# Performance work log

Measured on AMD Instinct MI355X. Metric: run time of the kernel, lower is better.

Reference implementation:

```python
"""Hybrid macaron decoder layer with parallel head groups (Hymba-style integration).

Per layer (pre-RMSNorm everywhere, residual stream shared by all sub-layers):
  x = x + 1/2 * SwiGLU_1(RMSNorm(x))                          # macaron half-step FFN (before mixing)
  h = RMSNorm(x)
  z = h @ W_in   (one combined projection; columns partitioned among head groups)
     -> [u_A | v_A]                 : chunked causal spatial-gating MLP groups (mixer A)
     -> [c_q | c_kv | k_rope]        : multi-head latent attention groups (mixer B)
  y = concat(RMSNorm_g(A(u_A, v_A)), RMSNorm_h(B(c_q, c_kv, k_rope))) @ W_out
  x = x + y
  x = x + 1/2 * SwiGLU_2(RMSNorm(x))                          # macaron half-step FFN (after mixing)

Inputs:  x (BATCH, SEQ, D_MODEL) float32, positions (BATCH, SEQ) int32, per-layer weights
         stacked along a leading DEPTH axis.
Output:  (BATCH, SEQ, D_MODEL) float32.
"""
import jax, jax.numpy as jnp
from jax import lax

D_MODEL = 2048
BATCH = 16
SEQ = 2048
DEPTH = 1

MIX_WIDTH = D_MODEL
GMLP_WIDTH = MIX_WIDTH // 2
GMLP_GROUP_DIM = 128
GMLP_GROUPS = GMLP_WIDTH // GMLP_GROUP_DIM
GMLP_CHUNK = 128
V_HEAD_DIM = 128
MLA_HEADS = (MIX_WIDTH - GMLP_WIDTH) // V_HEAD_DIM
QK_NOPE_DIM = 128
QK_ROPE_DIM = 64
QK_HEAD_DIM = QK_NOPE_DIM + QK_ROPE_DIM
Q_LORA_RANK = 512
KV_LORA_RANK = 512
ROPE_THETA = 10000.0
ATTN_BLOCK = 128
IN_COLS = 2 * GMLP_WIDTH + Q_LORA_RANK + KV_LORA_RANK + QK_ROPE_DIM
D_FF = 5504
EPS = 1e-6


def rmsnorm(x, g):
    """RMS normalisation over the last axis, statistics in float32."""
    x32 = x.astype(jnp.float32)
    y = x32 * lax.rsqrt(jnp.mean(x32 * x32, axis=-1, keepdims=True) + EPS)
    return (y * g.astype(jnp.float32)).astype(x.dtype)


def swiglu(x, w_gate, w_up, w_down):
    return (jax.nn.silu(x @ w_gate) * (x @ w_up)) @ w_down


def rope_tables(positions):
    """positions (B,S) int32 -> cos, sin of shape (B,S,1,QK_ROPE_DIM//2), float32."""
    half = QK_ROPE_DIM // 2
    inv_freq = 1.0 / (ROPE_THETA ** (jnp.arange(half, dtype=jnp.float32) / half))
    ang = positions.astype(jnp.float32)[..., None] * inv_freq
    return jnp.cos(ang)[:, :, None, :], jnp.sin(ang)[:, :, None, :]


def apply_rope(x, cos, sin):
    """Half-split rotary on x (B,S,H,QK_ROPE_DIM)."""
    x1, x2 = jnp.split(x.astype(jnp.float32), 2, axis=-1)
    return jnp.concatenate([x1 * cos - x2 * sin, x2 * cos + x1 * sin], axis=-1).astype(x.dtype)


def gmlp_mixer(z, v_norm_g, w_s, b_s):
    """Chunked causal spatial gating: u * (tril(W_s) v + b) inside each 128-position chunk.
    z: (B,S,2*GMLP_WIDTH); w_s: (G,T,T); b_s: (G,T). Returns (B,S,GMLP_WIDTH)."""
    B, S, _ = z.shape
    z = jax.nn.gelu(z, approximate=False)
    u, v = jnp.split(z, 2, axis=-1)
    v = rmsnorm(v, v_norm_g)
    n_chunks = S // GMLP_CHUNK
    v = v.reshape(B, n_chunks, GMLP_CHUNK, GMLP_GROUPS, GMLP_GROUP_DIM)
    w_causal = jnp.tril(w_s)
    mixed = jnp.einsum('gts,bcsgd->bctgd', w_causal, v) + b_s.T[None, None, :, :, None]
    return u * mixed.reshape(B, S, GMLP_WIDTH)


def mla_mixer(c_q, c_kv, k_rope, cos, sin, q_norm_g, w_q_up, kv_norm_g, w_kv_up,
              q_head_g, k_head_g):
    """Multi-head latent attention with decoupled rotary key and per-head QK RMS-norm.
    c_q (B,S,Q_LORA_RANK), c_kv (B,S,KV_LORA_RANK), k_rope (B,S,QK_ROPE_DIM).
    Returns (B,S,MLA_HEADS,V_HEAD_DIM)."""
    B, S, _ = c_q.shape
    q = (rmsnorm(c_q, q_norm_g) @ w_q_up).reshape(B, S, MLA_HEADS, QK_HEAD_DIM)
    kv = (rmsnorm(c_kv, kv_norm_g) @ w_kv_up).reshape(B, S, MLA_HEADS, QK_NOPE_DIM + V_HEAD_DIM)
    k_nope, v = jnp.split(kv, [QK_NOPE_DIM], axis=-1)
    k_r = jnp.broadcast_to(k_rope[:, :, None, :], (B, S, MLA_HEADS, QK_ROPE_DIM))
    k = jnp.concatenate([k_nope, k_r], axis=-1)
    q = rmsnorm(q, q_head_g)
    k = rmsnorm(k, k_head_g)
    q = jnp.concatenate([q[..., :QK_NOPE_DIM], apply_rope(q[..., QK_NOPE_DIM:], cos, sin)], axis=-1)
    k = jnp.concatenate([k[..., :QK_NOPE_DIM], apply_rope(k[..., QK_NOPE_DIM:], cos, sin)], axis=-1)
    scale = QK_HEAD_DIM ** -0.5
    outs = []
    for i in range(S // ATTN_BLOCK):
        q_blk = q[:, i * ATTN_BLOCK:(i + 1) * ATTN_BLOCK]
        kv_len = (i + 1) * ATTN_BLOCK
        s = jnp.einsum('bqhd,bkhd->bhqk', q_blk, k[:, :kv_len]).astype(jnp.float32) * scale
        q_pos = i * ATTN_BLOCK + jnp.arange(ATTN_BLOCK)
        mask = q_pos[:, None] >= jnp.arange(kv_len)[None, :]
        s = jnp.where(mask[None, None], s, jnp.float32(-1e30))
        p = jax.nn.softmax(s, axis=-1).astype(v.dtype)
        outs.append(jnp.einsum('bhqk,bkhd->bqhd', p, v[:, :kv_len]))
    return jnp.concatenate(outs, axis=1)


def setup_inputs(seed: int = 0) -> dict:
    key = jax.random.key(seed)
    ks = jax.random.split(key, 32)
    f32 = jnp.float32

    def normal(k, shape, scale):
        return jax.random.normal(k, shape, f32) * scale

    def gain(k, shape):
        return 1.0 + 0.05 * jax.random.normal(k, shape, f32)

    L = DEPTH
    x = jax.random.normal(ks[0], (BATCH, SEQ, D_MODEL), f32)
    offsets = jax.random.randint(ks[1], (BATCH, 1), 0, 4096, dtype=jnp.int32)
    positions = (offsets + jnp.arange(SEQ, dtype=jnp.int32)[None, :]).astype(jnp.int32)
    return {
        "x": x,
        "positions": positions,
        "ffn1_norm_g": gain(ks[2], (L, D_MODEL)),
        "ffn1_w_gate": normal(ks[3], (L, D_MODEL, D_FF), D_MODEL ** -0.5),
        "ffn1_w_up": normal(ks[4], (L, D_MODEL, D_FF), D_MODEL ** -0.5),
        "ffn1_w_down": normal(ks[5], (L, D_FF, D_MODEL), D_FF ** -0.5),
        "mix_norm_g": gain(ks[6], (L, D_MODEL)),
        "w_in": normal(ks[7], (L, D_MODEL, IN_COLS), D_MODEL ** -0.5),
        "gmlp_v_norm_g": gain(ks[8], (L, GMLP_WIDTH)),
        "gmlp_w_s": normal(ks[9], (L, GMLP_GROUPS, GMLP_CHUNK, GMLP_CHUNK), 0.5 * GMLP_CHUNK ** -0.5),
        "gmlp_b_s": 1.0 + 0.1 * jax.random.normal(ks[10], (L, GMLP_GROUPS, GMLP_CHUNK), f32),
        "mla_q_norm_g": gain(ks[11], (L, Q_LORA_RANK)),
        "mla_w_q_up": normal(ks[12], (L, Q_LORA_RANK, MLA_HEADS * QK_HEAD_DIM), Q_LORA_RANK ** -0.5),
        "mla_kv_norm_g": gain(ks[13], (L, KV_LORA_RANK)),
        "mla_w_kv_up": normal(ks[14], (L, KV_LORA_RANK, MLA_HEADS * (QK_NOPE_DIM + V_HEAD_DIM)), KV_LORA_RANK ** -0.5),
        "mla_q_head_g": gain(ks[15], (L, QK_HEAD_DIM)),
        "mla_k_head_g": gain(ks[16], (L, QK_HEAD_DIM)),
        "gmlp_out_g": gain(ks[17], (L, GMLP_GROUPS, GMLP_GROUP_DIM)),
        "mla_out_g": gain(ks[18], (L, MLA_HEADS, V_HEAD_DIM)),
        "w_out": normal(ks[19], (L, MIX_WIDTH, D_MODEL), MIX_WIDTH ** -0.5),
        "ffn2_norm_g": gain(ks[20], (L, D_MODEL)),
        "ffn2_w_gate": normal(ks[21], (L, D_MODEL, D_FF), D_MODEL ** -0.5),
        "ffn2_w_up": normal(ks[22], (L, D_MODEL, D_FF), D_MODEL ** -0.5),
        "ffn2_w_down": normal(ks[23], (L, D_FF, D_MODEL), D_FF ** -0.5),
    }


def reference(x, positions, ffn1_norm_g, ffn1_w_gate, ffn1_w_up, ffn1_w_down, mix_norm_g, w_in,
              gmlp_v_norm_g, gmlp_w_s, gmlp_b_s, mla_q_norm_g, mla_w_q_up, mla_kv_norm_g,
              mla_w_kv_up, mla_q_head_g, mla_k_head_g, gmlp_out_g, mla_out_g, w_out,
              ffn2_norm_g, ffn2_w_gate, ffn2_w_up, ffn2_w_down):
    B, S, _ = x.shape
    cos, sin = rope_tables(positions)
    split_pts = [2 * GMLP_WIDTH, 2 * GMLP_WIDTH + Q_LORA_RANK,
                 2 * GMLP_WIDTH + Q_LORA_RANK + KV_LORA_RANK]
    for l in range(DEPTH):
        x = x + 0.5 * swiglu(rmsnorm(x, ffn1_norm_g[l]), ffn1_w_gate[l], ffn1_w_up[l], ffn1_w_down[l])
        h = rmsnorm(x, mix_norm_g[l])
        z = h @ w_in[l]
        z_a, c_q, c_kv, k_rope = jnp.split(z, split_pts, axis=-1)
        y_a = gmlp_mixer(z_a, gmlp_v_norm_g[l], gmlp_w_s[l], gmlp_b_s[l])
        y_a = rmsnorm(y_a.reshape(B, S, GMLP_GROUPS, GMLP_GROUP_DIM), gmlp_out_g[l])
        y_b = mla_mixer(c_q, c_kv, k_rope, cos, sin, mla_q_norm_g[l], mla_w_q_up[l],
                        mla_kv_norm_g[l], mla_w_kv_up[l], mla_q_head_g[l], mla_k_head_g[l])
        y_b = rmsnorm(y_b, mla_out_g[l])
        y = jnp.concatenate([y_a.reshape(B, S, GMLP_WIDTH), y_b.reshape(B, S, MLA_HEADS * V_HEAD_DIM)], axis=-1)
        x = x + y @ w_out[l]
        x = x + 0.5 * swiglu(rmsnorm(x, ffn2_norm_g[l]), ffn2_w_gate[l], ffn2_w_up[l], ffn2_w_down[l])
    return x
```

## Files before the change

kernel.hip:

```cpp
#include <hip/hip_runtime.h>
#include <hip/hip_cooperative_groups.h>
#include <cstdio>
#include <cstdint>
namespace cg = cooperative_groups;

#ifndef MK_MULTI
#define MK_MULTI 0
#endif

constexpr int BATCH = 16, SEQ = 2048, DM = 2048, MTOK = BATCH * SEQ, DFF = 5504, NGU = 2 * DFF;
constexpr int ZLD = 3328;
constexpr int NH = 8, QKD = 192, VD = 128, QW = NH * QKD  ;
constexpr float EPS = 1e-6f;

namespace pg8 {
#define PG8_LAS __attribute__((address_space(3)))
typedef unsigned short bf16_t;
typedef short bf16x8 __attribute__((ext_vector_type(8)));
typedef float f32x4 __attribute__((ext_vector_type(4)));
typedef float f32x2 __attribute__((ext_vector_type(2)));
typedef unsigned u32x4 __attribute__((ext_vector_type(4)));
typedef unsigned u32x2 __attribute__((ext_vector_type(2)));
typedef __bf16 bf16x2_t __attribute__((ext_vector_type(2)));
constexpr int BM = 256, BK = 64, HALF = 128, HTB = HALF * BK * 2  , STAGE_BYTES = 8 * HTB, NXCD = 8, WGM = 8;
// ... 10 lines not shown
    __host__ __device__ void init(int M, int N, int G_, int c_) { nM = M / BM; nN = N / BM; nwg = nM * nN; G = G_; c = c_; }
    __host__ __device__ bool next(int i, Unit& u) const {
        const long L = (long)i * G + c; if (L >= nwg) return false;
        int wgid = (int)L; { const int q = nwg / NXCD, r = nwg % NXCD, xcd = wgid % NXCD, off = wgid / NXCD; wgid = (xcd < r ? xcd * (q + 1) : r * (q + 1) + (xcd - r) * q) + off; }
        const int nig = WGM * nN, gid = wgid / nig, fm = gid * WGM, gsz = (nM - fm) < WGM ? (nM - fm) : WGM;
        u.pm = fm + ((wgid % nig) % gsz); u.pn = (wgid % nig) / gsz; return true;
    }
};

__device__ __forceinline__ unsigned cvt_pk_bf16(float lo, float hi) { f32x2 v = {lo, hi}; bf16x2_t b = __builtin_convertvector(v, bf16x2_t); return __builtin_bit_cast(unsigned, b); }
__device__ __forceinline__ f32x2 gelu_pk(f32x2 v) {
    const f32x2 av = __builtin_elementwise_abs(v), d = av * 0.2316418882f + 1.0f;
    f32x2 t; t.x = __builtin_amdgcn_rcpf(d.x); t.y = __builtin_amdgcn_rcpf(d.y);
    f32x2 q = t * 0.5307027145f + (-0.7265760135f); q = q * t + 0.7107068705f; q = q * t + (-0.142248368f); q = q * t + 0.127414796f; q = q * t;
    const f32x2 s = (v * v) * (-0.72134752044f);
    f32x2 e; e.x = __builtin_amdgcn_exp2f(s.x); e.y = __builtin_amdgcn_exp2f(s.y);
    const f32x2 m = v * (q * e), r = v - m;
    f32x2 o; o.x = v.x < 0.f ? m.x : r.x; o.y = v.y < 0.f ? m.y : r.y; return o;
}
__device__ __forceinline__ f32x4 gelu4(f32x4 v) { f32x2 a = gelu_pk((f32x2){v[0], v[1]}), b = gelu_pk((f32x2){v[2], v[3]}); return (f32x4){a.x, a.y, b.x, b.y}; }
__device__ __forceinline__ float silu_mul(float g, float u) { return g * u * __builtin_amdgcn_rcpf(1.0f + __builtin_amdgcn_exp2f(-1.4426950408889634f * g)); }

struct Epi {
    int mode; bf16_t* O; int ldc; const float* base; float* out; float alpha; int gelu_tiles;
    __device__ __forceinline__ void operator()(const f32x4 (&acc)[2][2][4][2], const Unit& u, int wr, int wc, int fr, int fq) const {
        const int row0 = u.pm * BM + wr * 64 + fr;
        if (mode == 3) {
            const int col0 = u.pn * BM + wc * 32 + 4 * fq;
#pragma unroll
            for (int ai = 0; ai < 2; ++ai)
#pragma unroll
                for (int m = 0; m < 4; ++m) { const size_t off = (size_t)(row0 + ai * HALF + m * 16) * ldc + col0;
#pragma unroll
                    for (int bj = 0; bj < 2; ++bj)
#pragma unroll
                        for (int n = 0; n < 2; ++n) { const f32x4 bs = *(const f32x4*)(base + off + bj * HALF + n * 16); *(f32x4*)(out + off + bj * HALF + n * 16) = bs + acc[ai][bj][m][n] * alpha; }
                    if (m & 1) asm volatile("" ::: "memory"); }
        } else if (mode == 2) {
            const int col0 = u.pn * HALF + wc * 32 + 8 * fq;
#pragma unroll
            for (int ai = 0; ai < 2; ++ai)
#pragma unroll
                for (int m = 0; m < 4; ++m) { bf16_t* rowp = O + (size_t)(row0 + ai * HALF + m * 16) * ldc + col0;
                    const f32x4 g0 = acc[ai][0][m][0], g1 = acc[ai][0][m][1], u0 = acc[ai][1][m][0], u1 = acc[ai][1][m][1];
                    u32x4 w; w.x = cvt_pk_bf16(silu_mul(g0[0], u0[0]), silu_mul(g0[1], u0[1])); w.y = cvt_pk_bf16(silu_mul(g0[2], u0[2]), silu_mul(g0[3], u0[3]));
                    w.z = cvt_pk_bf16(silu_mul(g1[0], u1[0]), silu_mul(g1[1], u1[1])); w.w = cvt_pk_bf16(silu_mul(g1[2], u1[2]), silu_mul(g1[3], u1[3]));
                    *(u32x4*)rowp = w; }
        } else {
            const int col0 = u.pn * BM + wc * 32 + 8 * fq; const bool act = (mode == 1) && (u.pn < gelu_tiles);
#pragma unroll
            for (int ai = 0; ai < 2; ++ai)
#pragma unroll
                for (int m = 0; m < 4; ++m) { bf16_t* rowp = O + (size_t)(row0 + ai * HALF + m * 16) * ldc + col0;
#pragma unroll
                    for (int bj = 0; bj < 2; ++bj) { f32x4 v0 = acc[ai][bj][m][0], v1 = acc[ai][bj][m][1];
                        if (act) { v0 = gelu4(v0); v1 = gelu4(v1); }
                        u32x4 w; w.x = cvt_pk_bf16(v0[0], v0[1]); w.y = cvt_pk_bf16(v0[2], v0[3]); w.z = cvt_pk_bf16(v1[0], v1[1]); w.w = cvt_pk_bf16(v1[2], v1[3]);
                        *(u32x4*)(rowp + bj * HALF) = w; } }
        }
    }
};

__device__ __forceinline__ void gemm_phase(PG8_LAS unsigned char* lds, const Gemm g, const StaticOrder& S, const Epi& E, const int tid) {
    const int wid = __builtin_amdgcn_readfirstlane(tid >> 6), lane = tid & 63, wr = wid >> 2, wc = wid & 3, fr = lane & 15, fq = lane >> 4;
    const int K = g.K, nt = K / BK; const bool perm = (E.mode != 3);
    unsigned voffA[2], voffB[2];
#pragma unroll
    for (int i = 0; i < 2; ++i) { int R, C; stage_rc(tid * 16 + i * 8192, R, C); const int Rb = perm ? ((R & ~31) + perm32(R & 31)) : R;
        voffA[i] = (unsigned)(R * g.lda + C) * 2u; voffB[i] = (unsigned)(Rb * g.ldb + C) * 2u; }
    const size_t kstep = (size_t)(BK * 2);
    const size_t hstepA = (size_t)HALF * g.lda * 2, hstepB = (size_t)HALF * g.ldb * 2;
    const size_t tstepA = 2 * hstepA, tstepB = 2 * hstepB;
    const unsigned ldsw = (unsigned)wid * 1024u;
    const int aoff = lds_byte(wr * 64 + fr, fq * 8), boff = lds_byte(wc * 32 + fr, fq * 8);
#define PG8_SA(b, h) (((b) * 2 + (h)) * HTB)
#define PG8_SB(b, h) ((4 + (b) * 2 + (h)) * HTB)
#define PG8_STAGE(bufoff, gbase, voff) do { _Pragma("unroll") for (int _i = 0; _i < 2; ++_i) \
        __builtin_amdgcn_global_load_lds((const unsigned*)((const char*)(gbase) + (voff)[_i]), (PG8_LAS unsigned*)(lds + (bufoff) + ldsw + _i * 8192), 16, 0, 0); } while (0)
#define PG8_LDA(dst, b, h) do { _Pragma("unroll") for (int m = 0; m < 4; ++m) _Pragma("unroll") for (int k = 0; k < 2; ++k) dst[m][k] = *(const PG8_LAS bf16x8*)(lds + PG8_SA(b, h) + aoff + m * 2048 + k * 1024); } while (0)
#define PG8_LDB(dst, b, h) do { _Pragma("unroll") for (int n = 0; n < 2; ++n) _Pragma("unroll") for (int k = 0; k < 2; ++k) dst[n][k] = *(const PG8_LAS bf16x8*)(lds + PG8_SB(b, h) + boff + n * 2048 + k * 1024); } while (0)
#define PG8_MMA(ai, bj, At, Bt) do { __builtin_amdgcn_s_setprio(1); _Pragma("unroll") for (int m = 0; m < 4; ++m) _Pragma("unroll") for (int n = 0; n < 2; ++n) _Pragma("unroll") for (int k = 0; k < 2; ++k) \
        acc[ai][bj][m][n] = __builtin_amdgcn_mfma_f32_16x16x32_bf16(Bt[n][k], At[m][k], acc[ai][bj][m][n], 0, 0, 0); __builtin_amdgcn_s_setprio(0); } while (0)
// ... 63 lines not shown
#undef PG8_BAR
#undef PG8_SCHED
}
}

#define LAS __attribute__((address_space(3)))
typedef unsigned short bf16;
typedef float f32x4 __attribute__((ext_vector_type(4)));
typedef float f32x16 __attribute__((ext_vector_type(16)));
typedef short bf16x8 __attribute__((ext_vector_type(8)));
typedef unsigned u32x4 __attribute__((ext_vector_type(4)));
typedef unsigned u32x2 __attribute__((ext_vector_type(2)));
using pg8::cvt_pk_bf16;
__device__ __forceinline__ float bf_lo(unsigned u) { return __uint_as_float(u << 16); }
__device__ __forceinline__ float bf_hi(unsigned u) { return __uint_as_float(u & 0xffff0000u); }
__device__ __forceinline__ float wave_sum(float v) {
#pragma unroll
    for (int o = 1; o < 64; o <<= 1) v += __shfl_xor(v, o);
    return v;
}

constexpr size_t MiB = 1u << 20;
constexpr size_t WS_WGU1 = 2 * MiB, WS_WD1 = 46 * MiB, WS_WGU2 = 68 * MiB, WS_WD2 = 112 * MiB, WS_WIN = 134 * MiB, WS_WQ = 147 * MiB + MiB / 2, WS_WK = 149 * MiB, WS_WV = 150 * MiB, WS_WOUT = 151 * MiB;
constexpr size_t WS_XN = 160 * MiB;
constexpr size_t WS_Y = WS_XN;
constexpr size_t WS_H = 288 * MiB;
constexpr size_t WS_Z = 288 * MiB;
constexpr size_t WS_QRAW = 496 * MiB;
constexpr size_t WS_KRAW = 632 * MiB;
constexpr size_t WS_VT = 696 * MiB;
constexpr size_t WS_Q = 760 * MiB;
constexpr size_t WS_K = 856 * MiB;
constexpr size_t WS_END = 952 * MiB;
static_assert(WS_WGU1 + (size_t)NGU * DM * 2 <= WS_WD1 && WS_WD1 + (size_t)DM * DFF * 2 <= WS_WGU2 && WS_WGU2 + (size_t)NGU * DM * 2 <= WS_WD2 && WS_WD2 + (size_t)DM * DFF * 2 <= WS_WIN, "ws map 1");
static_assert(WS_WIN + (size_t)ZLD * DM * 2 <= WS_WQ && WS_WQ + (size_t)QW * 512 * 2 <= WS_WK && WS_WK + 1024 * 512 * 2 <= WS_WV && WS_WV + 1024 * 512 * 2 <= WS_WOUT && WS_WOUT + (size_t)DM * DM * 2 <= WS_XN, "ws map 2");
static_assert(WS_XN + (size_t)MTOK * DM * 2 <= WS_H && WS_H + (size_t)MTOK * DFF * 2 <= WS_KRAW && WS_Z + (size_t)MTOK * ZLD * 2 <= WS_QRAW && WS_QRAW + (size_t)MTOK * QW * 2 <= WS_KRAW, "ws map 3");
static_assert(WS_KRAW + (size_t)MTOK * 1024 * 2 <= WS_VT && WS_VT + (size_t)MTOK * 1024 * 2 <= WS_Q && WS_Q + (size_t)MTOK * QW * 2 <= WS_K && WS_K + (size_t)MTOK * QW * 2 <= WS_END, "ws map 4");

__device__ __forceinline__ unsigned f2bf(float f) { unsigned u = __builtin_bit_cast(unsigned, f); return (u + 0x7fffu + ((u >> 16) & 1u)) >> 16; }
__device__ __forceinline__ unsigned pk2(float lo, float hi) { return f2bf(lo) | (f2bf(hi) << 16); }
__device__ __forceinline__ void transpose_item(const float* W, int N, bf16* dst  , int K, int k0, int n0, LAS float* scr, int lane) {
#pragma unroll 8
    for (int i = 0; i < 32; ++i) { const int kk = 2 * i + (lane >> 5); scr[kk * 33 + (lane & 31)] = W[(size_t)(k0 + kk) * N + n0 + (lane & 31)]; }
    asm volatile("s_waitcnt lgkmcnt(0)" ::: "memory");
    const int c = lane & 7;
#pragma unroll
    for (int j = 0; j < 4; ++j) { const int n = (lane >> 3) + 8 * j; const LAS float* s = scr + (8 * c) * 33 + n;
        u32x4 o; o.x = pk2(s[0 * 33], s[1 * 33]); o.y = pk2(s[2 * 33], s[3 * 33]); o.z = pk2(s[4 * 33], s[5 * 33]); o.w = pk2(s[6 * 33], s[7 * 33]);
        *(u32x4*)(dst + (size_t)n * K + k0 + 8 * c) = o; }
    asm volatile("s_waitcnt lgkmcnt(0)" ::: "memory");
}
__device__ __forceinline__ void rms_row_to_bf16(const float* xrow, const float* g, bf16* orow, int lane) {
    const f32x4* xr = (const f32x4*)xrow + lane; const f32x4* gr = (const f32x4*)g + lane;
    f32x4 v[8]; float s = 0.f;
#pragma unroll
    for (int j = 0; j < 8; ++j) { v[j] = xr[64 * j]; s += (v[j].x * v[j].x + v[j].y * v[j].y) + (v[j].z * v[j].z + v[j].w * v[j].w); }
    const float r = 1.0f / sqrtf(wave_sum(s) * (1.0f / DM) + EPS);
    u32x2* o8 = (u32x2*)orow + lane;
#pragma unroll
    for (int j = 0; j < 8; ++j) { const f32x4 gg = gr[64 * j]; u32x2 w; w.x = cvt_pk_bf16(v[j].x * r * gg.x, v[j].y * r * gg.y); w.y = cvt_pk_bf16(v[j].z * r * gg.z, v[j].w * r * gg.w); o8[64 * j] = w; }
}

__device__ __forceinline__ void p0_weights(LAS unsigned char* lds, unsigned char* ws, const float* wg1, const float* wu1, const float* wd1, const float* wg2, const float* wu2, const float* wd2,
                                           const float* win, const float* wq, const float* wkv, const float* wout, int gw, int NGW, int wave, int lane) {
    LAS float* scr = (LAS float*)(lds + wave * 8448);
    constexpr int I_F = (DM / 64) * (DFF / 32);
    constexpr int I_IN = (DM / 64) * (3136 / 32), I_Q = (512 / 64) * (QW / 32), I_KV = (512 / 64) * (2048 / 32), I_O = (DM / 64) * (DM / 32);
    constexpr int NITEMS = 6 * I_F + I_IN + I_Q + I_KV + I_O;
    for (int it = gw; it < NITEMS; it += NGW) {
        int r = it;
        if (r < 6 * I_F) {
            const int which = r / I_F; r -= which * I_F; const int ffn = which / 3, kind = which % 3;
            if (kind < 2) { const float* W = wg1; if (which == 1) W = wu1; if (which == 3) W = wg2; if (which == 4) W = wu2; bf16* D = (bf16*)(ws + (ffn ? WS_WGU2 : WS_WGU1));
                const int nblk = DFF / 32, kb = r / nblk, nb = r % nblk, n0 = nb * 32; const int drow = (n0 / 128) * 256 + (n0 % 128) + kind * 128;
                transpose_item(W, DFF, D + (size_t)drow * DM, DM, kb * 64, n0, scr, lane); }
            else { const float* W = wd1; if (ffn) W = wd2; bf16* D = (bf16*)(ws + (ffn ? WS_WD2 : WS_WD1));
                const int nblk = DM / 32, kb = r / nblk, nb = r % nblk, n0 = nb * 32;
                transpose_item(W, DM, D + (size_t)n0 * DFF, DFF, kb * 64, n0, scr, lane); }
            continue;
        }
        r -= 6 * I_F;
        if (r < I_IN) { const int nblk = 3136 / 32, kb = r / nblk, nb = r % nblk, n0 = nb * 32; transpose_item(win, 3136, (bf16*)(ws + WS_WIN) + (size_t)n0 * DM, DM, kb * 64, n0, scr, lane); continue; }
        r -= I_IN;
        if (r < I_Q) { const int nblk = QW / 32, kb = r / nblk, nb = r % nblk, n0 = nb * 32; transpose_item(wq, QW, (bf16*)(ws + WS_WQ) + (size_t)n0 * 512, 512, kb * 64, n0, scr, lane); continue; }
        r -= I_Q;
        if (r < I_KV) { const int nblk = 2048 / 32, kb = r / nblk, nb = r % nblk, n0 = nb * 32; const int h = n0 >> 8, c = n0 & 255;
            bf16* D = (c < 128) ? (bf16*)(ws + WS_WK) + (size_t)(h * 128 + c) * 512 : (bf16*)(ws + WS_WV) + (size_t)(h * 128 + c - 128) * 512;
            transpose_item(wkv, 2048, D, 512, kb * 64, n0, scr, lane); continue; }
        r -= I_KV;
        { const int nblk = DM / 32, kb = r / nblk, nb = r % nblk, n0 = nb * 32; transpose_item(wout, DM, (bf16*)(ws + WS_WOUT) + (size_t)n0 * DM, DM, kb * 64, n0, scr, lane); }
    }
    { u32x4* z = (u32x4*)((bf16*)(ws + WS_WIN) + (size_t)3136 * DM); const int n16 = (ZLD - 3136) * DM * 2 / 16;
      for (int i = gw * 64 + lane; i < n16; i += NGW * 64) z[i] = (u32x4){0u, 0u, 0u, 0u}; }
}

__device__ __forceinline__ void znorm_seg16(bf16* p, const float* g, float invn, int lane, int nvec  ) {
    u32x4 a[2]; float s = 0.f;
#pragma unroll
    for (int j = 0; j < 2; ++j) if (j < nvec) { a[j] = *(const u32x4*)(p + j * 512 + lane * 8);
#pragma unroll
        for (int k = 0; k < 4; ++k) { const float lo = bf_lo(a[j][k]), hi = bf_hi(a[j][k]); s += lo * lo + hi * hi; } }
    const float r = 1.0f / sqrtf(wave_sum(s) * invn + EPS);
#pragma unroll
    for (int j = 0; j < 2; ++j) if (j < nvec) { const f32x4 g0 = *(const f32x4*)(g + j * 512 + lane * 8), g1 = *(const f32x4*)(g + j * 512 + lane * 8 + 4); u32x4 w;
        w.x = cvt_pk_bf16(bf_lo(a[j].x) * r * g0.x, bf_hi(a[j].x) * r * g0.y); w.y = cvt_pk_bf16(bf_lo(a[j].y) * r * g0.z, bf_hi(a[j].y) * r * g0.w);
        w.z = cvt_pk_bf16(bf_lo(a[j].z) * r * g1.x, bf_hi(a[j].z) * r * g1.y); w.w = cvt_pk_bf16(bf_lo(a[j].w) * r * g1.z, bf_hi(a[j].w) * r * g1.w);
        *(u32x4*)(p + j * 512 + lane * 8) = w; }
}

__device__ const double ROPE_REV[32] = {0.15915494309189535, 0.11934937021124886, 0.08949940160889101, 0.06711508300522726, 0.050329212104487035, 0.03774158471741977, 0.0283021958306234, 0.02122365276477766,
    0.015915494309189534, 0.011934937021124886, 0.008949940160889102, 0.006711508300522725, 0.005032921210448704, 0.003774158471741977, 0.00283021958306234, 0.0021223652764777662,
    0.0015915494309189536, 0.0011934937021124885, 0.0008949940160889102, 0.0006711508300522726, 0.0005032921210448703, 0.00037741584717419774, 0.00028302195830623395, 0.0002122365276477766,
    0.00015915494309189535, 0.00011934937021124886, 8.949940160889102e-05, 6.711508300522725e-05, 5.0329212104487035e-05, 3.774158471741978e-05, 2.8302195830623396e-05, 2.122365276477766e-05};
constexpr float QSCALE = 0.07216878364870322f * 1.4426950408889634f;
// ... 131 lines not shown
        __syncthreads();
    }
    const float l = l_run + __shfl_xor(l_run, 32), inv = 1.0f / l;
    float ss = 0.f;
#pragma unroll
    for (int d = 0; d < 4; ++d)
#pragma unroll
        for (int r = 0; r < 16; ++r) { o[d][r] *= inv; ss += o[d][r] * o[d][r]; }
    ss += __shfl_xor(ss, 32);
    const float rn = 1.0f / sqrtf(ss * (1.0f / VD) + EPS);
    bf16* yp = Y + (tok0 + qrow) * DM + 1024 + h * VD + 4 * hi; const float* gp = gout + h * VD + 4 * hi;
#pragma unroll
    for (int d = 0; d < 4; ++d)
#pragma unroll
        for (int r4 = 0; r4 < 4; ++r4) { const f32x4 g = *(const f32x4*)(gp + 32 * d + 8 * r4); u32x2 w;
            w.x = cvt_pk_bf16(o[d][4 * r4] * rn * g.x, o[d][4 * r4 + 1] * rn * g.y); w.y = cvt_pk_bf16(o[d][4 * r4 + 2] * rn * g.z, o[d][4 * r4 + 3] * rn * g.w);
            *(u32x2*)(yp + 32 * d + 8 * r4) = w; }
}
}

namespace gm {
constexpr int WP = 272;
constexpr int WBYTES = 128 * WP;
__device__ __forceinline__ void gmlp_phase(LAS unsigned char* lds, const bf16* Z, const float* w_s, const float* b_s, const float* gout, bf16* Y, int vcu, int G, const int tid) {
    const int lane = tid & 63, l16 = lane & 15, q4 = lane >> 4; const int wid = __builtin_amdgcn_readfirstlane(tid >> 6);
    int gcur = -1;
    for (int un = vcu; un < 2048; un += G) {
        const int g = un & 7, bc = un >> 3;
        const size_t tok0 = (size_t)bc * 128;
        __syncthreads();
        if (g != gcur) {
            gcur = g;
#pragma unroll
            for (int i = 0; i < 8; ++i) { const int p = tid + 512 * i, t = p >> 5, s = (p & 31) * 4; const f32x4 w = *(const f32x4*)(w_s + (size_t)g * 16384 + t * 128 + s);
                u32x2 o; o.x = cvt_pk_bf16(s <= t ? w.x : 0.f, s + 1 <= t ? w.y : 0.f); o.y = cvt_pk_bf16(s + 2 <= t ? w.z : 0.f, s + 3 <= t ? w.w : 0.f);
                *(LAS u32x2*)(lds + t * WP + s * 2) = o; }
        }
#pragma unroll
        for (int i = 0; i < 4; ++i) { const int p = tid + 512 * i, s = p >> 4, seg = p & 15; const u32x4 v = *(const u32x4*)(Z + (tok0 + s) * ZLD + 1024 + g * 128 + seg * 8);
            LAS unsigned short* dst = (LAS unsigned short*)(lds + WBYTES + (seg * 8) * WP + s * 2);
#pragma unroll
            for (int k = 0; k < 4; ++k) { dst[(2 * k) * (WP / 2)] = (unsigned short)(v[k] & 0xffffu); dst[(2 * k + 1) * (WP / 2)] = (unsigned short)(v[k] >> 16); } }
        __syncthreads();
        pg8::f32x4 acc[8];
#pragma unroll
        for (int d = 0; d < 8; ++d) acc[d] = (pg8::f32x4){0.f, 0.f, 0.f, 0.f};
        const int nsb = (wid >> 1) + 1;
        for (int sb = 0; sb < nsb; ++sb) {
            const bf16x8 wf = *(const LAS bf16x8*)(lds + (16 * wid + l16) * WP + sb * 64 + q4 * 16);
#pragma unroll
            for (int d = 0; d < 8; ++d) { const bf16x8 vf = *(const LAS bf16x8*)(lds + WBYTES + (16 * d + l16) * WP + sb * 64 + q4 * 16); acc[d] = __builtin_amdgcn_mfma_f32_16x16x32_bf16(vf, wf, acc[d], 0, 0, 0); }
        }
        const int t = 16 * wid + l16; const float bs = b_s[g * 128 + t];
        const bf16* up = Z + (tok0 + t) * ZLD + g * 128 + 4 * q4;
        float ss = 0.f;
#pragma unroll
        for (int d = 0; d < 8; ++d) { const u32x2 uu = *(const u32x2*)(up + 16 * d);
            acc[d][0] = bf_lo(uu.x) * (acc[d][0] + bs); acc[d][1] = bf_hi(uu.x) * (acc[d][1] + bs); acc[d][2] = bf_lo(uu.y) * (acc[d][2] + bs); acc[d][3] = bf_hi(uu.y) * (acc[d][3] + bs);
            ss += (acc[d][0] * acc[d][0] + acc[d][1] * acc[d][1]) + (acc[d][2] * acc[d][2] + acc[d][3] * acc[d][3]); }
        ss += __shfl_xor(ss, 16); ss += __shfl_xor(ss, 32);
        const float rn = 1.0f / sqrtf(ss * (1.0f / 128.0f) + EPS);
        bf16* yp = Y + (tok0 + t) * DM + g * 128 + 4 * q4; const float* gp = gout + g * 128 + 4 * q4;
#pragma unroll
        for (int d = 0; d < 8; ++d) { const f32x4 gg = *(const f32x4*)(gp + 16 * d); u32x2 w; w.x = cvt_pk_bf16(acc[d][0] * rn * gg.x, acc[d][1] * rn * gg.y); w.y = cvt_pk_bf16(acc[d][2] * rn * gg.z, acc[d][3] * rn * gg.w);
            *(u32x2*)(yp + 16 * d) = w; }
    }
}
}

constexpr int LDS_BYTES = 147456;
constexpr int NPHASE = 13;
struct Args { const float* in[24]; float* out; unsigned char* ws; int ph_lo, ph_hi; };

__global__ void __launch_bounds__(512, 2) fwd_megakernel(Args a) {
    extern __shared__ __attribute__((aligned(16))) unsigned char lds_raw[];
    LAS unsigned char* lds = (LAS unsigned char*)lds_raw;
    cg::grid_group grid = cg::this_grid();
    const int G = gridDim.x, bx = blockIdx.x; const int vcu = (G % 8 == 0) ? (bx % 8) * (G / 8) + bx / 8 : bx;
    const int NGW = G * 8;
    for (int ph = a.ph_lo; ph < a.ph_hi; ++ph) {
    int tid = threadIdx.x; asm volatile("" : "+v"(tid));
    unsigned char* ws = a.ws; asm volatile("" : "+s"(ws)); float* out = a.out; asm volatile("" : "+s"(out));
    const int lane = tid & 63, wave = __builtin_amdgcn_readfirstlane(tid >> 6), gw = vcu * 8 + wave;
    bf16* XN = (bf16*)(ws + WS_XN); bf16* Yb = (bf16*)(ws + WS_Y); bf16* H = (bf16*)(ws + WS_H); bf16* Z = (bf16*)(ws + WS_Z);
    bf16* QRAW = (bf16*)(ws + WS_QRAW); bf16* KRAW = (bf16*)(ws + WS_KRAW); bf16* VT = (bf16*)(ws + WS_VT); bf16* Qb = (bf16*)(ws + WS_Q); bf16* Kb = (bf16*)(ws + WS_K);
        const bool is_gemm = (ph == 1 || ph == 2 || ph == 4 || ph == 6 || ph == 9 || ph == 11 || ph == 12);
        if (is_gemm) {
            const int nsub = (ph == 6) ? 3 : 1;
            for (int sub = 0; sub < nsub; ++sub) {
                pg8::Gemm g; pg8::Epi E; E.mode = 0; E.O = nullptr; E.ldc = 0; E.base = nullptr; E.out = nullptr; E.alpha = 0.f; E.gelu_tiles = 0;
                if (ph == 1 || ph == 11) { g = pg8::Gemm{XN, (const bf16*)(ws + (ph == 1 ? WS_WGU1 : WS_WGU2)), MTOK, NGU, DM, DM, DM}; E.mode = 2; E.O = H; E.ldc = DFF; }
                else if (ph == 2 || ph == 12) { g = pg8::Gemm{H, (const bf16*)(ws + (ph == 2 ? WS_WD1 : WS_WD2)), MTOK, DM, DFF, DFF, DFF}; E.mode = 3; E.base = (ph == 2) ? a.in[0] : out; E.out = out; E.ldc = DM; E.alpha = 0.5f; }
                else if (ph == 4) { g = pg8::Gemm{XN, (const bf16*)(ws + WS_WIN), MTOK, ZLD, DM, DM, DM}; E.mode = 1; E.O = Z; E.ldc = ZLD; E.gelu_tiles = 8; }
                else if (ph == 9) { g = pg8::Gemm{Yb, (const bf16*)(ws + WS_WOUT), MTOK, DM, DM, DM, DM}; E.mode = 3; E.base = out; E.out = out; E.ldc = DM; E.alpha = 1.0f; }
                else if (sub == 0) { g = pg8::Gemm{Z + 2048, (const bf16*)(ws + WS_WQ), MTOK, QW, 512, ZLD, 512}; E.O = QRAW; E.ldc = QW; }
                else if (sub == 1) { g = pg8::Gemm{Z + 2560, (const bf16*)(ws + WS_WK), MTOK, 1024, 512, ZLD, 512}; E.O = KRAW; E.ldc = 1024; }
                else { g = pg8::Gemm{(const bf16*)(ws + WS_WV), Z + 2560, 1024, MTOK, 512, 512, ZLD}; E.O = VT; E.ldc = MTOK; }
                pg8::StaticOrder S; S.init(g.M, g.N, G, bx);
#ifndef NO_GEMM
                pg8::gemm_phase(lds, g, S, E, tid);
#endif
            }
#ifndef NO_GM
            if (ph == 6) gm::gmlp_phase(lds, Z, a.in[9], a.in[10], a.in[17], Yb, vcu, G, tid);
#endif
        } else if (ph == 0) {
            p0_weights(lds, ws, a.in[3], a.in[4], a.in[5], a.in[21], a.in[22], a.in[23], a.in[7], a.in[12], a.in[14], a.in[19], gw, NGW, wave, lane);
            for (int m = gw; m < MTOK; m += NGW) rms_row_to_bf16(a.in[0] + (size_t)m * DM, a.in[2], XN + (size_t)m * DM, lane);
        } else if (ph == 3 || ph == 10) {
            const float* gsel = (ph == 3) ? a.in[6] : a.in[20];
            for (int m = gw; m < MTOK; m += NGW) rms_row_to_bf16(out + (size_t)m * DM, gsel, XN + (size_t)m * DM, lane);
        } else if (ph == 5) {
            for (int m = gw; m < MTOK; m += NGW) { bf16* zr = Z + (size_t)m * ZLD;
                znorm_seg16(zr + 1024, a.in[8], 1.0f / 1024.0f, lane, 2); znorm_seg16(zr + 2048, a.in[11], 1.0f / 512.0f, lane, 1); znorm_seg16(zr + 2560, a.in[13], 1.0f / 512.0f, lane, 1); }
        } else if (ph == 7) {
            for (int m = gw; m < MTOK; m += NGW) qk_token(m, (const int*)a.in[1], QRAW, KRAW, Z, a.in[15], a.in[16], Qb, Kb, lane);
        } else if (ph == 8) {
            for (int v = vcu; v < 256; v += G) { const int bh = v >> 1, s0 = (v & 1) * 2;
#pragma unroll 1
                for (int i = 0; i < 4; ++i) { const int qb = (i == 0) ? 7 - s0 : (i == 1) ? s0 : (i == 2) ? 6 - s0 : s0 + 1;
#ifndef NO_ATT
                    att::attn_unit(lds, Qb, Kb, VT, Yb, a.in[18], bh >> 3, bh & 7, qb, tid);
#endif
                } }
        }
        if (ph + 1 < a.ph_hi) grid.sync();
    }
}

extern "C" void kernel_launch(void* const* d_in, const int* in_sizes, int n_in, void* d_out, int out_size, void* d_ws, size_t ws_size, hipStream_t stream) {
    static int grid = 0;
    if (grid == 0) {
        if (n_in != 24 || out_size != MTOK * DM || ws_size < WS_END) { fprintf(stderr, "kernel_launch: unexpected problem (n_in %d, out %d, ws %zu); nothing launched\n", n_in, out_size, ws_size); grid = -1; return; }
        int dev = 0, cus = 0, per_cu = 0;
        if (hipGetDevice(&dev) != hipSuccess || hipDeviceGetAttribute(&cus, hipDeviceAttributeMultiprocessorCount, dev) != hipSuccess) { grid = -1; return; }
        if (hipFuncSetAttribute((const void*)fwd_megakernel, hipFuncAttributeMaxDynamicSharedMemorySize, LDS_BYTES) != hipSuccess) { fprintf(stderr, "kernel_launch: hipFuncSetAttribute failed\n"); grid = -1; return; }
        if (hipOccupancyMaxActiveBlocksPerMultiprocessor(&per_cu, (const void*)fwd_megakernel, 512, LDS_BYTES) != hipSuccess || per_cu < 1) { fprintf(stderr, "kernel_launch: occupancy query says %d\n", per_cu); per_cu = 1; }
        (void)hipGetLastError();
        grid = cus * per_cu;
        if (grid % 8 != 0 || grid > 2048) grid = cus;
    }
    if (grid < 0) return;
    Args a{};
    for (int i = 0; i < 24; ++i) a.in[i] = (const float*)d_in[i];
    a.out = (float*)d_out; a.ws = (unsigned char*)d_ws;
#if MK_MULTI
    for (int ph = 0; ph < NPHASE; ++ph) { a.ph_lo = ph; a.ph_hi = ph + 1; hipLaunchKernelGGL(fwd_megakernel, dim3(grid), dim3(512), LDS_BYTES, stream, a); }
#else
    a.ph_lo = 0; a.ph_hi = NPHASE;
// ... 6 lines not shown
```

Before: 5.708 ms.

## Fold RMSNorm gains into weights and fuse row statistics into GEMM epilogues

Removes three standalone normalization phases (pre-mixer RMSNorm, pre-FFN2 RMSNorm, and the z-segment norms) by folding the gain vectors into the transposed weights during weight prep. The per-row sum of squares is accumulated with atomics inside the residual and projection GEMM epilogues, and the rsqrt scaling is applied in the consuming GEMM epilogues or the gMLP load. Each removed phase also removes a grid-wide sync and a full pass over activations. In exchange the epilogues carry extra atomics and scaling work, the rsqrt scaling is applied to the accumulator after the bf16 matmul rather than before quantization (a rounding change), and a zeroed stats buffer is added. Debug macros FORCE_MODE and DUP_MASK are also added.

Measured after the change: 5.591 ms. 1.02x faster.

```diff
diff --git a/kernel.hip b/kernel.hip
--- a/kernel.hip
+++ b/kernel.hip
@@ -56,42 +56,66 @@
 __device__ __forceinline__ float silu_mul(float g, float u) { return g * u * __builtin_amdgcn_rcpf(1.0f + __builtin_amdgcn_exp2f(-1.4426950408889634f * g)); }
 
 struct Epi {
-    int mode; bf16_t* O; int ldc; const float* base; float* out; float alpha; int gelu_tiles;
+    int mode; bf16_t* O; int ldc; const float* base; float* out; float alpha; const float* rs; float rs_invn; bf16_t* xb; float* ss_out;
     __device__ __forceinline__ void operator()(const f32x4 (&acc)[2][2][4][2], const Unit& u, int wr, int wc, int fr, int fq) const {
         const int row0 = u.pm * BM + wr * 64 + fr;
+#ifdef FORCE_MODE
+        const int mode = FORCE_MODE;
+#endif
         if (mode == 3) {
             const int col0 = u.pn * BM + wc * 32 + 4 * fq;
 #pragma unroll
             for (int ai = 0; ai < 2; ++ai)
 #pragma unroll
-                for (int m = 0; m < 4; ++m) { const size_t off = (size_t)(row0 + ai * HALF + m * 16) * ldc + col0;
+                for (int m = 0; m < 4; ++m) { const int row = row0 + ai * HALF + m * 16; const size_t off = (size_t)row * ldc + col0; float ssr = 0.f;
 #pragma unroll
                     for (int bj = 0; bj < 2; ++bj)
 #pragma unroll
-                        for (int n = 0; n < 2; ++n) { const f32x4 bs = *(const f32x4*)(base + off + bj * HALF + n * 16); *(f32x4*)(out + off + bj * HALF + n * 16) = bs + acc[ai][bj][m][n] * alpha; }
+                        for (int n = 0; n < 2; ++n) { const f32x4 bs = *(const f32x4*)(base + off + bj * HALF + n * 16); const f32x4 o = bs + acc[ai][bj][m][n] * alpha; *(f32x4*)(out + off + bj * HALF + n * 16) = o;
+                            if (xb) { ssr += (o[0] * o[0] + o[1] * o[1]) + (o[2] * o[2] + o[3] * o[3]); u32x2 w; w.x = cvt_pk_bf16(o[0], o[1]); w.y = cvt_pk_bf16(o[2], o[3]); *(u32x2*)(xb + off + bj * HALF + n * 16) = w; } }
+                    if (xb) { ssr += __shfl_xor(ssr, 16); ssr += __shfl_xor(ssr, 32); if (fq == 0) atomicAdd(ss_out + row, ssr); }
                     if (m & 1) asm volatile("" ::: "memory"); }
-        } else if (mode == 2) {
-            const int col0 = u.pn * HALF + wc * 32 + 8 * fq;
-#pragma unroll
-            for (int ai = 0; ai < 2; ++ai)
-#pragma unroll
-                for (int m = 0; m < 4; ++m) { bf16_t* rowp = O + (size_t)(row0 + ai * HALF + m * 16) * ldc + col0;
-                    const f32x4 g0 = acc[ai][0][m][0], g1 = acc[ai][0][m][1], u0 = acc[ai][1][m][0], u1 = acc[ai][1][m][1];
+            return;
+        }
+        f32x4 cs[2][2];
+#pragma unroll
+        for (int bj = 0; bj < 2; ++bj)
+#pragma unroll
+            for (int n = 0; n < 2; ++n) cs[bj][n] = (f32x4){1.f, 1.f, 1.f, 1.f};
+        if (mode == 4) {
+            const int c0 = u.pn * BM + wc * 32 + 8 * fq;
+#pragma unroll
+            for (int bj = 0; bj < 2; ++bj)
+#pragma unroll
+                for (int n = 0; n < 2; ++n) { const f32x4 s = *(const f32x4*)(rs + c0 + bj * HALF + 4 * n);
+#pragma unroll
+                    for (int i = 0; i < 4; ++i) cs[bj][n][i] = __builtin_amdgcn_rsqf(s[i] * rs_invn + 1e-6f); }
+        }
+        const bool rowscale = (rs != nullptr) && (mode != 4);
+        const bool act = (mode == 1) && (u.pn < 8), stat = (mode == 1) && (u.pn >= 4) && (u.pn < 12);
+        float* ssp = ss_out + (u.pn < 8 ? 0 : (u.pn < 10 ? 32768 : 65536));
+        const int col0 = (mode == 2 ? u.pn * HALF : u.pn * BM) + wc * 32 + 8 * fq;
+#pragma unroll
+        for (int ai = 0; ai < 2; ++ai)
+#pragma unroll
+            for (int m = 0; m < 4; ++m) { const int row = row0 + ai * HALF + m * 16; bf16_t* rowp = O + (size_t)row * ldc + col0;
+                float r = 1.0f; if (rowscale) r = __builtin_amdgcn_rsqf(rs[row] * rs_invn + 1e-6f);
+                if (mode == 2) {
+                    const f32x4 g0 = acc[ai][0][m][0] * r, g1 = acc[ai][0][m][1] * r, u0 = acc[ai][1][m][0] * r, u1 = acc[ai][1][m][1] * r;
                     u32x4 w; w.x = cvt_pk_bf16(silu_mul(g0[0], u0[0]), silu_mul(g0[1], u0[1])); w.y = cvt_pk_bf16(silu_mul(g0[2], u0[2]), silu_mul(g0[3], u0[3]));
                     w.z = cvt_pk_bf16(silu_mul(g1[0], u1[0]), silu_mul(g1[1], u1[1])); w.w = cvt_pk_bf16(silu_mul(g1[2], u1[2]), silu_mul(g1[3], u1[3]));
-                    *(u32x4*)rowp = w; }
-        } else {
-            const int col0 = u.pn * BM + wc * 32 + 8 * fq; const bool act = (mode == 1) && (u.pn < gelu_tiles);
-#pragma unroll
-            for (int ai = 0; ai < 2; ++ai)
-#pragma unroll
-                for (int m = 0; m < 4; ++m) { bf16_t* rowp = O + (size_t)(row0 + ai * HALF + m * 16) * ldc + col0;
-#pragma unroll
-                    for (int bj = 0; bj < 2; ++bj) { f32x4 v0 = acc[ai][bj][m][0], v1 = acc[ai][bj][m][1];
+                    *(u32x4*)rowp = w;
+                } else {
+                    float ssr = 0.f;
+#pragma unroll
+                    for (int bj = 0; bj < 2; ++bj) { f32x4 v0 = acc[ai][bj][m][0] * cs[bj][0] * r, v1 = acc[ai][bj][m][1] * cs[bj][1] * r;
                         if (act) { v0 = gelu4(v0); v1 = gelu4(v1); }
+                        ssr += (v0[0] * v0[0] + v0[1] * v0[1]) + (v0[2] * v0[2] + v0[3] * v0[3]) + (v1[0] * v1[0] + v1[1] * v1[1]) + (v1[2] * v1[2] + v1[3] * v1[3]);
                         u32x4 w; w.x = cvt_pk_bf16(v0[0], v0[1]); w.y = cvt_pk_bf16(v0[2], v0[3]); w.z = cvt_pk_bf16(v1[0], v1[1]); w.w = cvt_pk_bf16(v1[2], v1[3]);
-                        *(u32x4*)(rowp + bj * HALF) = w; } }
-        }
+                        *(u32x4*)(rowp + bj * HALF) = w; }
+                    if (stat) { ssr += __shfl_xor(ssr, 16); ssr += __shfl_xor(ssr, 32); if (fq == 0) atomicAdd(ssp + row, ssr); }
+                }
+            }
     }
 };
 
@@ -201,6 +225,8 @@
 
 constexpr size_t MiB = 1u << 20;
 constexpr size_t WS_WGU1 = 2 * MiB, WS_WD1 = 46 * MiB, WS_WGU2 = 68 * MiB, WS_WD2 = 112 * MiB, WS_WIN = 134 * MiB, WS_WQ = 147 * MiB + MiB / 2, WS_WK = 149 * MiB, WS_WV = 150 * MiB, WS_WOUT = 151 * MiB;
+constexpr size_t WS_SS = 0;
+constexpr size_t WS_XB2 = 632 * MiB;
 constexpr size_t WS_XN = 160 * MiB;
 constexpr size_t WS_Y = WS_XN;
 constexpr size_t WS_H = 288 * MiB;
@@ -218,9 +244,16 @@
 
 __device__ __forceinline__ unsigned f2bf(float f) { unsigned u = __builtin_bit_cast(unsigned, f); return (u + 0x7fffu + ((u >> 16) & 1u)) >> 16; }
 __device__ __forceinline__ unsigned pk2(float lo, float hi) { return f2bf(lo) | (f2bf(hi) << 16); }
-__device__ __forceinline__ void transpose_item(const float* W, int N, bf16* dst  , int K, int k0, int n0, LAS float* scr, int lane) {
-#pragma unroll 8
-    for (int i = 0; i < 32; ++i) { const int kk = 2 * i + (lane >> 5); scr[kk * 33 + (lane & 31)] = W[(size_t)(k0 + kk) * N + n0 + (lane & 31)]; }
+__device__ __forceinline__ void transpose_item(const float* W, int N, bf16* dst  , int K, int k0, int n0, LAS float* scr, int lane, const float* gk  ) {
+    float wv[32];
+#pragma unroll
+    for (int i = 0; i < 32; ++i) { const int kk = 2 * i + (lane >> 5); wv[i] = W[(size_t)(k0 + kk) * N + n0 + (lane & 31)]; }
+    if (gk) {
+#pragma unroll
+        for (int i = 0; i < 32; ++i) wv[i] *= gk[k0 + 2 * i + (lane >> 5)];
+    }
+#pragma unroll
+    for (int i = 0; i < 32; ++i) { const int kk = 2 * i + (lane >> 5); scr[kk * 33 + (lane & 31)] = wv[i]; }
     asm volatile("s_waitcnt lgkmcnt(0)" ::: "memory");
     const int c = lane & 7;
 #pragma unroll
@@ -241,7 +274,7 @@
 }
 
 __device__ __forceinline__ void p0_weights(LAS unsigned char* lds, unsigned char* ws, const float* wg1, const float* wu1, const float* wd1, const float* wg2, const float* wu2, const float* wd2,
-                                           const float* win, const float* wq, const float* wkv, const float* wout, int gw, int NGW, int wave, int lane) {
+                                           const float* win, const float* wq, const float* wkv, const float* wout, const float* g_mix, const float* g_ffn2, const float* g_q, const float* g_kv, int gw, int NGW, int wave, int lane) {
     LAS float* scr = (LAS float*)(lds + wave * 8448);
     constexpr int I_F = (DM / 64) * (DFF / 32);
     constexpr int I_IN = (DM / 64) * (3136 / 32), I_Q = (512 / 64) * (QW / 32), I_KV = (512 / 64) * (2048 / 32), I_O = (DM / 64) * (DM / 32);
@@ -252,23 +285,24 @@
             const int which = r / I_F; r -= which * I_F; const int ffn = which / 3, kind = which % 3;
             if (kind < 2) { const float* W = wg1; if (which == 1) W = wu1; if (which == 3) W = wg2; if (which == 4) W = wu2; bf16* D = (bf16*)(ws + (ffn ? WS_WGU2 : WS_WGU1));
                 const int nblk = DFF / 32, kb = r / nblk, nb = r % nblk, n0 = nb * 32; const int drow = (n0 / 128) * 256 + (n0 % 128) + kind * 128;
-                transpose_item(W, DFF, D + (size_t)drow * DM, DM, kb * 64, n0, scr, lane); }
+                transpose_item(W, DFF, D + (size_t)drow * DM, DM, kb * 64, n0, scr, lane, ffn ? g_ffn2 : nullptr); }
             else { const float* W = wd1; if (ffn) W = wd2; bf16* D = (bf16*)(ws + (ffn ? WS_WD2 : WS_WD1));
                 const int nblk = DM / 32, kb = r / nblk, nb = r % nblk, n0 = nb * 32;
-                transpose_item(W, DM, D + (size_t)n0 * DFF, DFF, kb * 64, n0, scr, lane); }
+                transpose_item(W, DM, D + (size_t)n0 * DFF, DFF, kb * 64, n0, scr, lane, nullptr); }
             continue;
         }
         r -= 6 * I_F;
-        if (r < I_IN) { const int nblk = 3136 / 32, kb = r / nblk, nb = r % nblk, n0 = nb * 32; transpose_item(win, 3136, (bf16*)(ws + WS_WIN) + (size_t)n0 * DM, DM, kb * 64, n0, scr, lane); continue; }
+        if (r < I_IN) { const int nblk = 3136 / 32, kb = r / nblk, nb = r % nblk, n0 = nb * 32; transpose_item(win, 3136, (bf16*)(ws + WS_WIN) + (size_t)n0 * DM, DM, kb * 64, n0, scr, lane, g_mix); continue; }
         r -= I_IN;
-        if (r < I_Q) { const int nblk = QW / 32, kb = r / nblk, nb = r % nblk, n0 = nb * 32; transpose_item(wq, QW, (bf16*)(ws + WS_WQ) + (size_t)n0 * 512, 512, kb * 64, n0, scr, lane); continue; }
+        if (r < I_Q) { const int nblk = QW / 32, kb = r / nblk, nb = r % nblk, n0 = nb * 32; transpose_item(wq, QW, (bf16*)(ws + WS_WQ) + (size_t)n0 * 512, 512, kb * 64, n0, scr, lane, g_q); continue; }
         r -= I_Q;
         if (r < I_KV) { const int nblk = 2048 / 32, kb = r / nblk, nb = r % nblk, n0 = nb * 32; const int h = n0 >> 8, c = n0 & 255;
             bf16* D = (c < 128) ? (bf16*)(ws + WS_WK) + (size_t)(h * 128 + c) * 512 : (bf16*)(ws + WS_WV) + (size_t)(h * 128 + c - 128) * 512;
-            transpose_item(wkv, 2048, D, 512, kb * 64, n0, scr, lane); continue; }
+            transpose_item(wkv, 2048, D, 512, kb * 64, n0, scr, lane, g_kv); continue; }
         r -= I_KV;
-        { const int nblk = DM / 32, kb = r / nblk, nb = r % nblk, n0 = nb * 32; transpose_item(wout, DM, (bf16*)(ws + WS_WOUT) + (size_t)n0 * DM, DM, kb * 64, n0, scr, lane); }
-    }
+        { const int nblk = DM / 32, kb = r / nblk, nb = r % nblk, n0 = nb * 32; transpose_item(wout, DM, (bf16*)(ws + WS_WOUT) + (size_t)n0 * DM, DM, kb * 64, n0, scr, lane, nullptr); }
+    }
+    { float* ssz = (float*)(ws + WS_SS); for (int i = gw * 64 + lane; i < 5 * MTOK; i += NGW * 64) ssz[i] = 0.f; }
     { u32x4* z = (u32x4*)((bf16*)(ws + WS_WIN) + (size_t)3136 * DM); const int n16 = (ZLD - 3136) * DM * 2 / 16;
       for (int i = gw * 64 + lane; i < n16; i += NGW * 64) z[i] = (u32x4){0u, 0u, 0u, 0u}; }
 }
@@ -446,7 +480,7 @@
 namespace gm {
 constexpr int WP = 272;
 constexpr int WBYTES = 128 * WP;
-__device__ __forceinline__ void gmlp_phase(LAS unsigned char* lds, const bf16* Z, const float* w_s, const float* b_s, const float* gout, bf16* Y, int vcu, int G, const int tid) {
+__device__ __forceinline__ void gmlp_phase(LAS unsigned char* lds, const bf16* Z, const float* w_s, const float* b_s, const float* gout, const float* ssv, const float* gv, bf16* Y, int vcu, int G, const int tid) {
     const int lane = tid & 63, l16 = lane & 15, q4 = lane >> 4; const int wid = __builtin_amdgcn_readfirstlane(tid >> 6);
     int gcur = -1;
     for (int un = vcu; un < 2048; un += G) {
@@ -462,9 +496,12 @@
         }
 #pragma unroll
         for (int i = 0; i < 4; ++i) { const int p = tid + 512 * i, s = p >> 4, seg = p & 15; const u32x4 v = *(const u32x4*)(Z + (tok0 + s) * ZLD + 1024 + g * 128 + seg * 8);
+            const float rv = __builtin_amdgcn_rsqf(ssv[tok0 + s] * (1.0f / 1024.0f) + EPS); const f32x4 g0 = *(const f32x4*)(gv + g * 128 + seg * 8), g1 = *(const f32x4*)(gv + g * 128 + seg * 8 + 4);
             LAS unsigned short* dst = (LAS unsigned short*)(lds + WBYTES + (seg * 8) * WP + s * 2);
-#pragma unroll
-            for (int k = 0; k < 4; ++k) { dst[(2 * k) * (WP / 2)] = (unsigned short)(v[k] & 0xffffu); dst[(2 * k + 1) * (WP / 2)] = (unsigned short)(v[k] >> 16); } }
+            const unsigned w0 = cvt_pk_bf16(bf_lo(v.x) * rv * g0.x, bf_hi(v.x) * rv * g0.y), w1 = cvt_pk_bf16(bf_lo(v.y) * rv * g0.z, bf_hi(v.y) * rv * g0.w);
+            const unsigned w2 = cvt_pk_bf16(bf_lo(v.z) * rv * g1.x, bf_hi(v.z) * rv * g1.y), w3 = cvt_pk_bf16(bf_lo(v.w) * rv * g1.z, bf_hi(v.w) * rv * g1.w);
+            dst[0 * (WP / 2)] = (unsigned short)(w0 & 0xffffu); dst[1 * (WP / 2)] = (unsigned short)(w0 >> 16); dst[2 * (WP / 2)] = (unsigned short)(w1 & 0xffffu); dst[3 * (WP / 2)] = (unsigned short)(w1 >> 16);
+            dst[4 * (WP / 2)] = (unsigned short)(w2 & 0xffffu); dst[5 * (WP / 2)] = (unsigned short)(w2 >> 16); dst[6 * (WP / 2)] = (unsigned short)(w3 & 0xffffu); dst[7 * (WP / 2)] = (unsigned short)(w3 >> 16); }
         __syncthreads();
         pg8::f32x4 acc[8];
 #pragma unroll
@@ -493,7 +530,10 @@
 }
 
 constexpr int LDS_BYTES = 147456;
-constexpr int NPHASE = 13;
+constexpr int NPHASE = 10;
+#ifndef DUP_MASK
+#define DUP_MASK 0
+#endif
 struct Args { const float* in[24]; float* out; unsigned char* ws; int ph_lo, ph_hi; };
 
 __global__ void __launch_bounds__(512, 2) fwd_megakernel(Args a) {
@@ -503,43 +543,42 @@
     const int G = gridDim.x, bx = blockIdx.x; const int vcu = (G % 8 == 0) ? (bx % 8) * (G / 8) + bx / 8 : bx;
     const int NGW = G * 8;
     for (int ph = a.ph_lo; ph < a.ph_hi; ++ph) {
+    int rep = 0;
+phase_again:
     int tid = threadIdx.x; asm volatile("" : "+v"(tid));
     unsigned char* ws = a.ws; asm volatile("" : "+s"(ws)); float* out = a.out; asm volatile("" : "+s"(out));
     const int lane = tid & 63, wave = __builtin_amdgcn_readfirstlane(tid >> 6), gw = vcu * 8 + wave;
     bf16* XN = (bf16*)(ws + WS_XN); bf16* Yb = (bf16*)(ws + WS_Y); bf16* H = (bf16*)(ws + WS_H); bf16* Z = (bf16*)(ws + WS_Z);
     bf16* QRAW = (bf16*)(ws + WS_QRAW); bf16* KRAW = (bf16*)(ws + WS_KRAW); bf16* VT = (bf16*)(ws + WS_VT); bf16* Qb = (bf16*)(ws + WS_Q); bf16* Kb = (bf16*)(ws + WS_K);
-        const bool is_gemm = (ph == 1 || ph == 2 || ph == 4 || ph == 6 || ph == 9 || ph == 11 || ph == 12);
+        const bool is_gemm = (ph == 1 || ph == 2 || ph == 3 || ph == 4 || ph == 7 || ph == 8 || ph == 9);
+        float* SS = (float*)(ws + WS_SS);
         if (is_gemm) {
-            const int nsub = (ph == 6) ? 3 : 1;
+            const int nsub = (ph == 4) ? 3 : 1;
             for (int sub = 0; sub < nsub; ++sub) {
-                pg8::Gemm g; pg8::Epi E; E.mode = 0; E.O = nullptr; E.ldc = 0; E.base = nullptr; E.out = nullptr; E.alpha = 0.f; E.gelu_tiles = 0;
-                if (ph == 1 || ph == 11) { g = pg8::Gemm{XN, (const bf16*)(ws + (ph == 1 ? WS_WGU1 : WS_WGU2)), MTOK, NGU, DM, DM, DM}; E.mode = 2; E.O = H; E.ldc = DFF; }
-                else if (ph == 2 || ph == 12) { g = pg8::Gemm{H, (const bf16*)(ws + (ph == 2 ? WS_WD1 : WS_WD2)), MTOK, DM, DFF, DFF, DFF}; E.mode = 3; E.base = (ph == 2) ? a.in[0] : out; E.out = out; E.ldc = DM; E.alpha = 0.5f; }
-                else if (ph == 4) { g = pg8::Gemm{XN, (const bf16*)(ws + WS_WIN), MTOK, ZLD, DM, DM, DM}; E.mode = 1; E.O = Z; E.ldc = ZLD; E.gelu_tiles = 8; }
-                else if (ph == 9) { g = pg8::Gemm{Yb, (const bf16*)(ws + WS_WOUT), MTOK, DM, DM, DM, DM}; E.mode = 3; E.base = out; E.out = out; E.ldc = DM; E.alpha = 1.0f; }
-                else if (sub == 0) { g = pg8::Gemm{Z + 2048, (const bf16*)(ws + WS_WQ), MTOK, QW, 512, ZLD, 512}; E.O = QRAW; E.ldc = QW; }
-                else if (sub == 1) { g = pg8::Gemm{Z + 2560, (const bf16*)(ws + WS_WK), MTOK, 1024, 512, ZLD, 512}; E.O = KRAW; E.ldc = 1024; }
-                else { g = pg8::Gemm{(const bf16*)(ws + WS_WV), Z + 2560, 1024, MTOK, 512, 512, ZLD}; E.O = VT; E.ldc = MTOK; }
+                pg8::Gemm g; pg8::Epi E; E.mode = 0; E.O = nullptr; E.ldc = 0; E.base = nullptr; E.out = nullptr; E.alpha = 0.f; E.rs = nullptr; E.rs_invn = 1.0f / DM; E.xb = nullptr; E.ss_out = nullptr;
+                if (ph == 1) { g = pg8::Gemm{XN, (const bf16*)(ws + WS_WGU1), MTOK, NGU, DM, DM, DM}; E.mode = 2; E.O = H; E.ldc = DFF; }
+                else if (ph == 8) { g = pg8::Gemm{(const bf16*)(ws + WS_XB2), (const bf16*)(ws + WS_WGU2), MTOK, NGU, DM, DM, DM}; E.mode = 2; E.O = H; E.ldc = DFF; E.rs = SS + MTOK; }
+                else if (ph == 2) { g = pg8::Gemm{H, (const bf16*)(ws + WS_WD1), MTOK, DM, DFF, DFF, DFF}; E.mode = 3; E.base = a.in[0]; E.out = out; E.ldc = DM; E.alpha = 0.5f; E.xb = XN; E.ss_out = SS; }
+                else if (ph == 9) { g = pg8::Gemm{H, (const bf16*)(ws + WS_WD2), MTOK, DM, DFF, DFF, DFF}; E.mode = 3; E.base = out; E.out = out; E.ldc = DM; E.alpha = 0.5f; }
+                else if (ph == 3) { g = pg8::Gemm{XN, (const bf16*)(ws + WS_WIN), MTOK, ZLD, DM, DM, DM}; E.mode = 1; E.O = Z; E.ldc = ZLD; E.rs = SS; E.ss_out = SS + 2 * MTOK; }
+                else if (ph == 7) { g = pg8::Gemm{Yb, (const bf16*)(ws + WS_WOUT), MTOK, DM, DM, DM, DM}; E.mode = 3; E.base = out; E.out = out; E.ldc = DM; E.alpha = 1.0f; E.xb = (bf16*)(ws + WS_XB2); E.ss_out = SS + MTOK; }
+                else if (sub == 0) { g = pg8::Gemm{Z + 2048, (const bf16*)(ws + WS_WQ), MTOK, QW, 512, ZLD, 512}; E.O = QRAW; E.ldc = QW; E.rs = SS + 3 * MTOK; E.rs_invn = 1.0f / 512.0f; }
+                else if (sub == 1) { g = pg8::Gemm{Z + 2560, (const bf16*)(ws + WS_WK), MTOK, 1024, 512, ZLD, 512}; E.O = KRAW; E.ldc = 1024; E.rs = SS + 4 * MTOK; E.rs_invn = 1.0f / 512.0f; }
+                else { g = pg8::Gemm{(const bf16*)(ws + WS_WV), Z + 2560, 1024, MTOK, 512, 512, ZLD}; E.mode = 4; E.O = VT; E.ldc = MTOK; E.rs = SS + 4 * MTOK; E.rs_invn = 1.0f / 512.0f; }
                 pg8::StaticOrder S; S.init(g.M, g.N, G, bx);
 #ifndef NO_GEMM
                 pg8::gemm_phase(lds, g, S, E, tid);
 #endif
             }
 #ifndef NO_GM
-            if (ph == 6) gm::gmlp_phase(lds, Z, a.in[9], a.in[10], a.in[17], Yb, vcu, G, tid);
+            if (ph == 4) gm::gmlp_phase(lds, Z, a.in[9], a.in[10], a.in[17], SS + 2 * MTOK, a.in[8], Yb, vcu, G, tid);
 #endif
         } else if (ph == 0) {
-            p0_weights(lds, ws, a.in[3], a.in[4], a.in[5], a.in[21], a.in[22], a.in[23], a.in[7], a.in[12], a.in[14], a.in[19], gw, NGW, wave, lane);
+            p0_weights(lds, ws, a.in[3], a.in[4], a.in[5], a.in[21], a.in[22], a.in[23], a.in[7], a.in[12], a.in[14], a.in[19], a.in[6], a.in[20], a.in[11], a.in[13], gw, NGW, wave, lane);
             for (int m = gw; m < MTOK; m += NGW) rms_row_to_bf16(a.in[0] + (size_t)m * DM, a.in[2], XN + (size_t)m * DM, lane);
-        } else if (ph == 3 || ph == 10) {
-            const float* gsel = (ph == 3) ? a.in[6] : a.in[20];
-            for (int m = gw; m < MTOK; m += NGW) rms_row_to_bf16(out + (size_t)m * DM, gsel, XN + (size_t)m * DM, lane);
         } else if (ph == 5) {
-            for (int m = gw; m < MTOK; m += NGW) { bf16* zr = Z + (size_t)m * ZLD;
-                znorm_seg16(zr + 1024, a.in[8], 1.0f / 1024.0f, lane, 2); znorm_seg16(zr + 2048, a.in[11], 1.0f / 512.0f, lane, 1); znorm_seg16(zr + 2560, a.in[13], 1.0f / 512.0f, lane, 1); }
-        } else if (ph == 7) {
             for (int m = gw; m < MTOK; m += NGW) qk_token(m, (const int*)a.in[1], QRAW, KRAW, Z, a.in[15], a.in[16], Qb, Kb, lane);
-        } else if (ph == 8) {
+        } else if (ph == 6) {
             for (int v = vcu; v < 256; v += G) { const int bh = v >> 1, s0 = (v & 1) * 2;
 #pragma unroll 1
                 for (int i = 0; i < 4; ++i) { const int qb = (i == 0) ? 7 - s0 : (i == 1) ? s0 : (i == 2) ? 6 - s0 : s0 + 1;
@@ -549,6 +588,9 @@
                 } }
         }
         if (ph + 1 < a.ph_hi) grid.sync();
+#if DUP_MASK
+        if (((DUP_MASK >> ph) & 1) && rep == 0) { rep = 1; if (ph + 1 >= a.ph_hi) grid.sync(); goto phase_again; }
+#endif
     }
 }
 
```
